# Optimization experiments

Hardware: AMD Instinct MI355X
Metric: run time of the kernel (lower is better)

Reference implementation:

```python
"""Hybrid diffusion / flow-matching backbone: 4 interleaved layers over latent tokens with a context prefix.

Inputs:
  x     (BATCH, SEQ, D_MODEL)      noisy latent tokens, flattened grid (row = t // GRID_W, col = t % GRID_W)
  c     (BATCH, D_MODEL)           per-sample conditioning vector (timestep + pooled condition)
  ctx   (BATCH, CTX_LEN, D_MODEL)  context tokens (no grid, no position)
  c_ctx (D_MODEL,)                 learned constant modulation vector for context tokens
  plus per-layer weights (see setup_inputs).
Output: (BATCH, SEQ, D_MODEL) latent stream after the final RMSNorm.

Layer i uses token mixer (i mod 3): 0 = multi-scale pooling mixer, 1 = grouped-query attention with
qk RMSNorm and 2-D axial rotary, 2 = 2-D neighbourhood attention with a learned relative-position bias.
Every layer is followed by a dense SwiGLU FFN. Context and latent tokens share all layer weights; context
tokens are modulated by c_ctx and read only context tokens; latent queries of the attention mixers attend in
one softmax to their latent keys plus all context keys.
"""
import jax, jax.numpy as jnp
from jax import lax

D_MODEL = 2048
BATCH = 2
SEQ = 4096
DEPTH = 4

GRID_W = 64
CTX_LEN = 256
N_MIXERS = 3
POOL_GROUPS = 4
POOL_WINDOWS = (2, 4, 8, 16)
POOL_GC = D_MODEL // POOL_GROUPS
HEAD_DIM = 128
GQA_HEADS = D_MODEL // HEAD_DIM
GQA_KV_HEADS = 4
GQA_GROUP = GQA_HEADS // GQA_KV_HEADS
Q_BLOCK = 128
ROPE_THETA = 10000.0
ROPE_AXIS_DIM = HEAD_DIM // 2
NAT_HEADS = D_MODEL // HEAD_DIM
NAT_KH = 8
NAT_KW = 16
FFN_HIDDEN = -(-8 * D_MODEL // (3 * 256)) * 256
NORM_EPS = 1e-6


def _rmsnorm(x, g):
    xf = x.astype(jnp.float32)
    y = xf * lax.rsqrt(jnp.mean(xf * xf, axis=-1, keepdims=True) + NORM_EPS)
    return y.astype(x.dtype) * g


def _modulate(h, shift, scale):
    return h * (1 + scale) + shift


def _ada(cvec, w, b):
    return jnp.split(jax.nn.silu(cvec) @ w + b, 6, axis=-1)


def _swiglu(h, w1, w3, w2):
    return (jax.nn.silu(h @ w1) * (h @ w3)) @ w2


def _centred_window_mean(x, w):
    b, n, ch = x.shape
    cs = lax.cumsum(x.astype(jnp.float32), axis=1)
    cs = jnp.concatenate([jnp.zeros((b, 1, ch), jnp.float32), cs], axis=1)
    t = jnp.arange(n)
    lo = jnp.clip(t - w // 2, 0, n)
    hi = jnp.clip(t + w - w // 2, 0, n)
    cnt = (hi - lo).astype(jnp.float32)
    return ((cs[:, hi] - cs[:, lo]) / cnt[None, :, None]).astype(x.dtype)


def _pool_mixer(h, w, ls):
    b, n, _ = h.shape
    g = h.reshape(b, n, POOL_GROUPS, POOL_GC)
    pooled = jnp.stack([_centred_window_mean(g[:, :, k], POOL_WINDOWS[k]) for k in range(POOL_GROUPS)], axis=2) - g
    return jnp.einsum('bngc,gcd->bngd', pooled, w).reshape(b, n, D_MODEL) * ls


def _axial_rope(n):
    t = jnp.arange(n)
    row = (t // GRID_W).astype(jnp.float32)
    col = (t % GRID_W).astype(jnp.float32)
    inv = ROPE_THETA ** (-jnp.arange(0, ROPE_AXIS_DIM, 2, dtype=jnp.float32) / ROPE_AXIS_DIM)
    ang = jnp.concatenate([row[:, None] * inv, col[:, None] * inv], axis=-1)
    return jnp.cos(ang), jnp.sin(ang)


def _apply_rope(x, cos, sin):
    xf = x.astype(jnp.float32).reshape(x.shape[:-1] + (HEAD_DIM // 2, 2))
    x1, x2 = xf[..., 0], xf[..., 1]
    c = cos[None, :, None]
    s = sin[None, :, None]
    y = jnp.stack([x1 * c - x2 * s, x1 * s + x2 * c], axis=-1)
    return y.reshape(x.shape).astype(x.dtype)


def _gqa_attend(q, k, v):
    s = jnp.einsum('bqkgd,bskd->bkgqs', q, k, preferred_element_type=jnp.float32) * (HEAD_DIM ** -0.5)
    p = jax.nn.softmax(s, axis=-1).astype(v.dtype)
    return jnp.einsum('bkgqs,bskd->bqkgd', p, v)


def _gqa_mixer(h_ctx, h_lat, wq, wk, wv, wo, gq, gk, need_ctx):
    def proj(h):
        b, n, _ = h.shape
        q = _rmsnorm((h @ wq).reshape(b, n, GQA_HEADS, HEAD_DIM), gq)
        k = _rmsnorm((h @ wk).reshape(b, n, GQA_KV_HEADS, HEAD_DIM), gk)
        v = (h @ wv).reshape(b, n, GQA_KV_HEADS, HEAD_DIM)
        return q, k, v

    qc, kc, vc = proj(h_ctx)
    ql, kl, vl = proj(h_lat)
    b, n, _ = h_lat.shape
    cos, sin = _axial_rope(n)
    ql = _apply_rope(ql, cos, sin)
    kl = _apply_rope(kl, cos, sin)
    k_all = jnp.concatenate([kc, kl], axis=1)
    v_all = jnp.concatenate([vc, vl], axis=1)
    nb = n // Q_BLOCK
    qb = ql.reshape(b, nb, Q_BLOCK, GQA_KV_HEADS, GQA_GROUP, HEAD_DIM).transpose(1, 0, 2, 3, 4, 5)
    ob = lax.map(lambda q: _gqa_attend(q, k_all, v_all), qb)
    y_lat = ob.transpose(1, 0, 2, 3, 4, 5).reshape(b, n, D_MODEL) @ wo
    y_ctx = None
    if need_ctx:
        bc, nc, _ = h_ctx.shape
        oc = _gqa_attend(qc.reshape(bc, nc, GQA_KV_HEADS, GQA_GROUP, HEAD_DIM), kc, vc)
        y_ctx = oc.reshape(bc, nc, D_MODEL) @ wo
    return y_ctx, y_lat


def _mha_attend(q, k, v):
    s = jnp.einsum('bqhd,bshd->bhqs', q, k, preferred_element_type=jnp.float32) * (HEAD_DIM ** -0.5)
    p = jax.nn.softmax(s, axis=-1).astype(v.dtype)
    return jnp.einsum('bhqs,bshd->bqhd', p, v)


def _nat_mixer(h_ctx, h_lat, wq, wk, wv, wo, rpb, need_ctx):
    def proj(h):
        b, n, _ = h.shape
        return tuple((h @ w).reshape(b, n, NAT_HEADS, HEAD_DIM) for w in (wq, wk, wv))

    qc, kc, vc = proj(h_ctx)
    ql, kl, vl = proj(h_lat)
    b, n, _ = h_lat.shape
    rows = n // GRID_W
    kh = min(NAT_KH, rows)
    kw = NAT_KW
    nk = kh * kw
    qg = ql.reshape(b, rows, GRID_W, NAT_HEADS, HEAD_DIM)
    kg = kl.reshape(b, rows, GRID_W, NAT_HEADS, HEAD_DIM)
    vg = vl.reshape(b, rows, GRID_W, NAT_HEADS, HEAD_DIM)
    cq = jnp.arange(GRID_W)
    cstart = jnp.clip(cq - kw // 2, 0, GRID_W - kw)
    col_idx = cstart[:, None] + jnp.arange(kw)[None, :]
    dc = col_idx - cq[:, None] + (NAT_KW - 1)
    scale = HEAD_DIM ** -0.5

    def row_fn(args):
        r, q_row = args
        rstart = jnp.clip(r - kh // 2, 0, rows - kh)
        kb = lax.dynamic_slice_in_dim(kg, rstart, kh, axis=1)
        vb = lax.dynamic_slice_in_dim(vg, rstart, kh, axis=1)
        kn = jnp.take(kb, col_idx, axis=2).transpose(0, 2, 1, 3, 4, 5).reshape(b, GRID_W, nk, NAT_HEADS, HEAD_DIM)
        vn = jnp.take(vb, col_idx, axis=2).transpose(0, 2, 1, 3, 4, 5).reshape(b, GRID_W, nk, NAT_HEADS, HEAD_DIM)
        dr = rstart + jnp.arange(kh) - r + (NAT_KH - 1)
        bias = rpb[:, dr[None, :, None], dc[:, None, :]].reshape(NAT_HEADS, GRID_W, nk).astype(jnp.float32)
        s_loc = jnp.einsum('bqhd,bqkhd->bhqk', q_row, kn, preferred_element_type=jnp.float32) * scale + bias[None]
        s_ctx = jnp.einsum('bqhd,bshd->bhqs', q_row, kc, preferred_element_type=jnp.float32) * scale
        p = jax.nn.softmax(jnp.concatenate([s_loc, s_ctx], axis=-1), axis=-1).astype(vn.dtype)
        return (jnp.einsum('bhqk,bqkhd->bqhd', p[..., :nk], vn)
                + jnp.einsum('bhqs,bshd->bqhd', p[..., nk:], vc))

    o = lax.map(row_fn, (jnp.arange(rows), qg.transpose(1, 0, 2, 3, 4)))
    y_lat = o.transpose(1, 0, 2, 3, 4).reshape(b, n, D_MODEL) @ wo
    y_ctx = None
    if need_ctx:
        bc, nc, _ = h_ctx.shape
        y_ctx = _mha_attend(qc, kc, vc).reshape(bc, nc, D_MODEL) @ wo
    return y_ctx, y_lat


def setup_inputs(seed: int = 0) -> dict:
    key = jax.random.key(seed)
    ks = iter(jax.random.split(key, 32))

    def nrm(shape, s):
        return jax.random.normal(next(ks), shape, jnp.float32) * s

    n_a = (DEPTH + 2) // 3
    n_b = (DEPTH + 1) // 3
    n_c = DEPTH // 3
    D, F = D_MODEL, FFN_HIDDEN
    return {
        "x": nrm((BATCH, SEQ, D), 1.0),
        "c": nrm((BATCH, D), 1.0),
        "ctx": nrm((BATCH, CTX_LEN, D), 1.0),
        "c_ctx": nrm((D,), 1.0),
        "ada_w": nrm((DEPTH, D, 6 * D), 0.5 * D ** -0.5),
        "ada_b": nrm((DEPTH, 6 * D), 0.02),
        "norm_g": 1.0 + nrm((DEPTH, 2, D), 0.02),
        "ffn_w1": nrm((DEPTH, D, F), D ** -0.5),
        "ffn_w3": nrm((DEPTH, D, F), D ** -0.5),
        "ffn_w2": nrm((DEPTH, F, D), F ** -0.5),
        "pool_w": nrm((n_a, POOL_GROUPS, POOL_GC, POOL_GC), POOL_GC ** -0.5),
        "pool_ls": 1.0 + nrm((n_a, D), 0.1),
        "gqa_wq": nrm((n_b, D, GQA_HEADS * HEAD_DIM), D ** -0.5),
        "gqa_wk": nrm((n_b, D, GQA_KV_HEADS * HEAD_DIM), D ** -0.5),
        "gqa_wv": nrm((n_b, D, GQA_KV_HEADS * HEAD_DIM), D ** -0.5),
        "gqa_wo": nrm((n_b, GQA_HEADS * HEAD_DIM, D), (GQA_HEADS * HEAD_DIM) ** -0.5),
        "gqa_qn": 1.0 + nrm((n_b, HEAD_DIM), 0.02),
        "gqa_kn": 1.0 + nrm((n_b, HEAD_DIM), 0.02),
        "nat_wq": nrm((n_c, D, NAT_HEADS * HEAD_DIM), D ** -0.5),
        "nat_wk": nrm((n_c, D, NAT_HEADS * HEAD_DIM), D ** -0.5),
        "nat_wv": nrm((n_c, D, NAT_HEADS * HEAD_DIM), D ** -0.5),
        "nat_wo": nrm((n_c, NAT_HEADS * HEAD_DIM, D), (NAT_HEADS * HEAD_DIM) ** -0.5),
        "nat_rpb": nrm((n_c, NAT_HEADS, 2 * NAT_KH - 1, 2 * NAT_KW - 1), 0.5),
        "final_g": 1.0 + nrm((D,), 0.02),
    }


def reference(x, c, ctx, c_ctx, ada_w, ada_b, norm_g, ffn_w1, ffn_w3, ffn_w2, pool_w, pool_ls,
              gqa_wq, gqa_wk, gqa_wv, gqa_wo, gqa_qn, gqa_kn,
              nat_wq, nat_wk, nat_wv, nat_wo, nat_rpb, final_g):
    xl, xc = x, ctx
    for i in range(DEPTH):
        kind, j = i % N_MIXERS, i // N_MIXERS
        need_ctx = i < DEPTH - 1
        sh1l, sc1l, g1l, sh2l, sc2l, g2l = [m[:, None, :] for m in _ada(c, ada_w[i], ada_b[i])]
        sh1c, sc1c, g1c, sh2c, sc2c, g2c = _ada(c_ctx, ada_w[i], ada_b[i])
        hl = _modulate(_rmsnorm(xl, norm_g[i, 0]), sh1l, sc1l)
        hc = _modulate(_rmsnorm(xc, norm_g[i, 0]), sh1c, sc1c)
        if kind == 0:
            yl = _pool_mixer(hl, pool_w[j], pool_ls[j])
            yc = _pool_mixer(hc, pool_w[j], pool_ls[j]) if need_ctx else None
        elif kind == 1:
            yc, yl = _gqa_mixer(hc, hl, gqa_wq[j], gqa_wk[j], gqa_wv[j], gqa_wo[j], gqa_qn[j], gqa_kn[j], need_ctx)
        else:
            yc, yl = _nat_mixer(hc, hl, nat_wq[j], nat_wk[j], nat_wv[j], nat_wo[j], nat_rpb[j], need_ctx)
        xl = xl + g1l * yl
        hl = _modulate(_rmsnorm(xl, norm_g[i, 1]), sh2l, sc2l)
        xl = xl + g2l * _swiglu(hl, ffn_w1[i], ffn_w3[i], ffn_w2[i])
        if need_ctx:
            xc = xc + g1c * yc
            hc = _modulate(_rmsnorm(xc, norm_g[i, 1]), sh2c, sc2c)
            xc = xc + g2c * _swiglu(hc, ffn_w1[i], ffn_w3[i], ffn_w2[i])
    return _rmsnorm(xl, final_g)
```

## Files before the change

kernel.hip:

```cpp
#include <hip/hip_runtime.h>
#include <cstdio>
#include <cstdint>

#ifndef EN
#define EN 0xffff
#endif
#ifndef MK_ONE_LAUNCH
#define MK_ONE_LAUNCH 1
#endif

constexpr int DM = 2048, NB = 2, SEQ = 4096, CTXL = 256, RB = SEQ + CTXL, MROWS = NB * RB, FF = 5632, HD = 128, NH = 16, KVH = 4, DEPTH = 4;
constexpr int PTILES = RB / 256;
constexpr float NORM_EPS = 1e-6f;
static_assert(RB % 256 == 0 && MROWS == 8704, "row layout");

#define GAS __attribute__((address_space(1)))
#define LAS __attribute__((address_space(3)))
typedef unsigned short bf16_t;
typedef float f32x4 __attribute__((ext_vector_type(4)));
typedef float f32x2 __attribute__((ext_vector_type(2)));
typedef unsigned u32x4 __attribute__((ext_vector_type(4)));
typedef unsigned u32x2 __attribute__((ext_vector_type(2)));
typedef short bf16x8 __attribute__((ext_vector_type(8)));
typedef _Float16 h16x2 __attribute__((ext_vector_type(2)));
// ... 32 lines not shown
        const long L = (long)i * G + c; if (L >= nwg) return false;
        int wgid = (int)L; { const int q = nwg / NXCD, r = nwg % NXCD, xcd = wgid % NXCD, off = wgid / NXCD; wgid = (xcd < r ? xcd * (q + 1) : r * (q + 1) + (xcd - r) * q) + off; }
        const int nig = WGM * nN, gid = wgid / nig, fm = gid * WGM, gsz = (nM - fm) < WGM ? (nM - fm) : WGM;
        u.pm = fm + ((wgid % nig) % gsz); u.pn = (wgid % nig) / gsz; u.srow = 0; u.kh = -1; return true;
    }
    __device__ __forceinline__ void a_ready(const Unit&) const {}
    __device__ __forceinline__ void done(const Unit&) const {}
};
struct LatOrder {
    static constexpr bool SPLIT = false;
    int nN, nwg, G, c;
    __host__ __device__ void init(int N, int G_, int c_) { nN = N / BM; nwg = 32 * nN; G = G_; c = c_; }
    __host__ __device__ bool next(int i, Unit& u) const {
        const long L = (long)i * G + c; if (L >= nwg) return false;
        int wgid = (int)L; { const int q = nwg / NXCD, r = nwg % NXCD, xcd = wgid % NXCD, off = wgid / NXCD; wgid = (xcd < r ? xcd * (q + 1) : r * (q + 1) + (xcd - r) * q) + off; }
        const int nig = WGM * nN, gid = wgid / nig, fm = gid * WGM;
        const int p = fm + ((wgid % nig) % WGM); u.pn = (wgid % nig) / WGM; u.pm = p + 1 + (p >= 16 ? 1 : 0); u.srow = (p >> 4) * RB + (p & 15) * 16; u.kh = -1; return true;
    }
    __device__ __forceinline__ void a_ready(const Unit&) const {}
    __device__ __forceinline__ void done(const Unit&) const {}
};
template <size_t XOFF, size_t FOFF> struct LatOrderSplit {
    static constexpr bool SPLIT = true;
    int nN, nwg, G, c, full, R; GAS unsigned char* wsb; unsigned gen; static constexpr size_t xoff = XOFF, foff = FOFF;
    __device__ __forceinline__ void init(int N, int G_, int c_) { nN = N / BM; nwg = 32 * nN; G = G_; c = c_; gen = 1u; R = nwg % G; if (R > 0 && 2 * R <= G && R % NXCD == 0) full = nwg - R; else { full = nwg; R = 0; } }
    __device__ __forceinline__ bool next(int i, Unit& u) const {
        const long L = (long)i * G + c; int wgid, kh = -1;
        if (L < full) wgid = (int)L;
        else { if (R == 0 || L >= full + 2 * R) return false; const int t = (int)(L - full); kh = t >= R ? 1 : 0; wgid = full + (t >= R ? t - R : t); }
        { const int q = nwg / NXCD, r = nwg % NXCD, xcd = wgid % NXCD, off = wgid / NXCD; wgid = (xcd < r ? xcd * (q + 1) : r * (q + 1) + (xcd - r) * q) + off; }
        const int nig = WGM * nN, gid = wgid / nig, fm = gid * WGM;
        const int p = fm + ((wgid % nig) % WGM); u.pn = (wgid % nig) / WGM; u.pm = p + 1 + (p >= 16 ? 1 : 0); u.srow = (p >> 4) * RB + (p & 15) * 16; u.kh = kh; return true;
    }
    __device__ __forceinline__ void a_ready(const Unit&) const {}
    __device__ __forceinline__ void done(const Unit&) const {}
};


__device__ __forceinline__ float rstd_of(float ss) { return __builtin_amdgcn_rsqf(ss * (1.0f / DM) + NORM_EPS); }
__device__ __forceinline__ void atomic_add_f32(gf32* p, float v) { (void)__builtin_amdgcn_global_atomic_fadd_f32(p, v); }

struct EpiRes {
    static constexpr bool PERM = true, AFTER_DRAIN = false;
    const gh16* base; gh16* out; const gf32* ada_l; int chunk; const gf32* ls;
    gb16* An; const gf32* gnext; const gf32* ada_n; int sc_chunk; gf32* stats;
    __device__ __forceinline__ void prefetch(const Unit&, PG8_LAS float*, int, int, int) const {}
    __device__ __forceinline__ void operator()(const f32x4 (&acc)[2][2][4][2], const Unit& u, int wr, int wc, int fr, int fq, const PG8_LAS float*) const {
        const int vec = (u.pm % PTILES == 0) ? 2 : (u.pm / PTILES);
// ... 231 lines not shown
    static constexpr bool PERM = true, AFTER_DRAIN = false;
    gb16* U; const gf32* stats; const gf32* bias;
    __device__ __forceinline__ void prefetch(const Unit& u, PG8_LAS float* area, int lane, int wr, int wc) const {
        asm volatile("" : "+v"(lane));
        const int vec = (u.pm % PTILES == 0) ? 2 : (u.pm / PTILES);
        const gf32* sp = stats + u.pm * BM + wr * 64 + lane;
        __builtin_amdgcn_global_load_lds((const GAS unsigned*)sp, (PG8_LAS unsigned*)area, 4, 0, 0);
        __builtin_amdgcn_global_load_lds((const GAS unsigned*)(sp + HALF), (PG8_LAS unsigned*)(area + 64), 4, 0, 0);
        __builtin_amdgcn_global_load_lds((const GAS unsigned*)(bias + (size_t)vec * (2 * FF) + u.pn * BM + (lane >> 5) * HALF + wc * 32 + (lane & 31)), (PG8_LAS unsigned*)(area + 128), 4, 0, 0);
    }
    __device__ __forceinline__ void operator()(const f32x4 (&acc)[2][2][4][2], const Unit& u, int wr, int wc, int fr, int fq, const PG8_LAS float* area, int aim = 3, int flip = 0) const {
        asm volatile("" : "+v"(fr), "+v"(fq));
        const int row0 = u.pm * BM + wr * 64 + fr;
        const int col0 = u.pn * HALF + wc * 32 + 8 * fq;
        const f32x4 bg0 = *(const PG8_LAS f32x4*)(area + 128 + 8 * fq), bg1 = *(const PG8_LAS f32x4*)(area + 128 + 8 * fq + 4), bu0 = *(const PG8_LAS f32x4*)(area + 160 + 8 * fq), bu1 = *(const PG8_LAS f32x4*)(area + 160 + 8 * fq + 4);
#pragma unroll
        for (int ai = 0; ai < 2; ++ai) { if (!((aim >> ai) & 1)) continue;
#pragma unroll
            for (int m = 0; m < 4; ++m) { const int h = ai ^ flip; const int row = row0 + h * HALF + m * 16; const float rs = rstd_of(area[h * 64 + m * 16 + fr]); gb16* rowp = U + (size_t)row * FF + col0;
                const f32x4 g0 = acc[ai][0][m][0] * rs + bg0, g1 = acc[ai][0][m][1] * rs + bg1, u0 = acc[ai][1][m][0] * rs + bu0, u1 = acc[ai][1][m][1] * rs + bu1;
                u32x4 w; w.x = silu_mul_pk((f32x2){g0[0], g0[1]}, (f32x2){u0[0], u0[1]}); w.y = silu_mul_pk((f32x2){g0[2], g0[3]}, (f32x2){u0[2], u0[3]});
                w.z = silu_mul_pk((f32x2){g1[0], g1[1]}, (f32x2){u1[0], u1[1]}); w.w = silu_mul_pk((f32x2){g1[2], g1[3]}, (f32x2){u1[2], u1[3]});
                *(gu32x4*)rowp = w; } }
    }
    __device__ __forceinline__ void strip(const f32x4 (&accS)[2], const Unit& u, int wr, int wc, int fr, int fq) const {
        asm volatile("" : "+v"(fr), "+v"(fq));
        const int row = u.srow + fr, c0 = wc * 32 + 8 * fq + 4 * wr; const float rs = rstd_of(stats[row]);
        const gf32* bp = bias + (size_t)2 * (2 * FF) + u.pn * BM + c0;
        const f32x4 g = accS[0] * rs + *(const gf32x4*)bp, up = accS[1] * rs + *(const gf32x4*)(bp + HALF);
        u32x2 w; w.x = silu_mul_pk((f32x2){g[0], g[1]}, (f32x2){up[0], up[1]}); w.y = silu_mul_pk((f32x2){g[2], g[3]}, (f32x2){up[2], up[3]});
        *(gu32x2*)(U + (size_t)row * FF + u.pn * HALF + c0) = w;
    }
};

template <class Epi, class Sched, bool ALIGN_EPI = false, bool SP2 = false>
__device__ __forceinline__ void gemm_phase(PG8_LAS unsigned char* lds, PG8_LAS unsigned char* pf, const Gemm g, const Sched& S, const Epi& E, int wv) {
    const int tid = tid_here(wv), wid = wv, lane = tid & 63, wr = wid >> 2, wc = wid & 3, fr = lane & 15, fq = lane >> 4;
    const int K = g.K, nt = K / BK, lda = g.lda;
    unsigned voffA[2], voffB[2];
#pragma unroll
    for (int i = 0; i < 2; ++i) { int R, C; stage_rc(tid * 16 + i * 8192, R, C); const int Rb = Epi::PERM ? ((R & ~31) + perm32(R & 31)) : R;
        voffA[i] = (unsigned)(R * lda + C) * 2u; voffB[i] = (unsigned)(Rb * K + C) * 2u; }
    const size_t kstep = (size_t)(BK * 2);
    const size_t hstepA = (size_t)HALF * lda * 2, hstepB = (size_t)HALF * K * 2;
    const size_t tstepA = 2 * hstepA, tstepB = 2 * hstepB;
    const unsigned ldsw = (unsigned)wid * 1024u;
    const int aoff = lds_byte(wr * 64 + fr, fq * 8), boff = lds_byte(wc * 32 + fr, fq * 8);
#define PG8_SA(b, h) (((b) * 2 + (h)) * HTB)
#define PG8_SB(b, h) ((4 + (b) * 2 + (h)) * HTB)
#define PG8_STAGE(bufoff, gbase, voff) do { _Pragma("unroll") for (int _i = 0; _i < 2; ++_i) \
        __builtin_amdgcn_global_load_lds((const GAS unsigned*)((const GAS char*)(gbase) + (voff)[_i]), (PG8_LAS unsigned*)(lds + (bufoff) + ldsw + _i * 8192), 16, 0, 0); } while (0)
#define PG8_LDA(dst, b, h) do { _Pragma("unroll") for (int m = 0; m < 4; ++m) _Pragma("unroll") for (int k = 0; k < 2; ++k) dst[m][k] = *(const PG8_LAS bf16x8*)(lds + PG8_SA(b, h) + aoff + m * 2048 + k * 1024); } while (0)
#define PG8_LDB(dst, b, h) do { _Pragma("unroll") for (int n = 0; n < 2; ++n) _Pragma("unroll") for (int k = 0; k < 2; ++k) dst[n][k] = *(const PG8_LAS bf16x8*)(lds + PG8_SB(b, h) + boff + n * 2048 + k * 1024); } while (0)
#define PG8_MMA(ai, bj, At, Bt) do { __builtin_amdgcn_s_setprio(1); _Pragma("unroll") for (int m = 0; m < 4; ++m) _Pragma("unroll") for (int n = 0; n < 2; ++n) _Pragma("unroll") for (int k = 0; k < 2; ++k) \
// ... 67 lines not shown
            PG8_WAIT_V(6); PG8_BAR; PG8_MMA(1, 1, At, B1); PG8_BAR;
            PG8_LDB(B0, 1, 0); PG8_SCHED; PG8_LDA(At, 1, 0); PG8_STAGE(PG8_SA(0, 1), a2 + hstepA, voffA);
            PG8_WAIT_L(8); PG8_BAR; PG8_WAIT_L(0); PG8_MMA(0, 0, At, B0); PG8_BAR; PG8_SCHED;
            PG8_LDB(B1, 1, 1); PG8_STAGE(PG8_SB(1, 0), b3, voffB);
            PG8_BAR; PG8_WAIT_L(0); PG8_MMA(0, 1, At, B1); PG8_BAR;
            PG8_LDA(At, 1, 1); PG8_STAGE(PG8_SA(1, 0), a3, voffA);
            PG8_BAR; PG8_WAIT_L(0); PG8_MMA(1, 0, At, B0); PG8_BAR; PG8_SCHED;
            PG8_STAGE(PG8_SB(1, 1), b3 + hstepB, voffB);
            PG8_WAIT_V(6); PG8_BAR; PG8_MMA(1, 1, At, B1); PG8_BAR;
            }
        }
        if constexpr (ALIGN_EPI) { if (wr == 0) PG8_BAR; }
        if constexpr (Sched::SPLIT) {
            int aim = 3, flip = 0;
            if (cur.kh >= 0) {
                const int kh = cur.kh, pair = S.c % S.R;
                const __amdgpu_buffer_rsrc_t rw = __builtin_amdgcn_make_buffer_rsrc((void*)(unsigned char*)(S.wsb + S.xoff + (size_t)(pair * 2 + (1 - kh)) * 131072), 0, 131072, 0x00020000);
                const __amdgpu_buffer_rsrc_t rr = __builtin_amdgcn_make_buffer_rsrc((void*)(unsigned char*)(S.wsb + S.xoff + (size_t)(pair * 2 + kh) * 131072), 0, 131072, 0x00020000);
                int tl = tid; asm volatile("" : "+v"(tl)); const int vo = tl * 16;
#pragma unroll
                for (int j = 0; j < 16; ++j) __builtin_amdgcn_raw_buffer_store_b128(__builtin_bit_cast(u32x4, acc[1][j >> 3][(j >> 1) & 3][j & 1]), rw, vo, j * 8192, 16);
                PG8_WAIT_V(0); PG8_BAR;
                if (tl == 0) { (void)__hip_atomic_fetch_add(&((unsigned*)(S.wsb + S.foff))[(pair * 2 + kh) * 16], 1u, __ATOMIC_RELAXED, __HIP_MEMORY_SCOPE_AGENT);
                    unsigned sp = 0; while (__hip_atomic_load(&((unsigned*)(S.wsb + S.foff))[(pair * 2 + (1 - kh)) * 16], __ATOMIC_RELAXED, __HIP_MEMORY_SCOPE_AGENT) < S.gen) { __builtin_amdgcn_s_sleep(1); if (++sp > (1u << 22)) break; } }
                PG8_BAR;
#pragma unroll
                for (int j = 0; j < 16; ++j) acc[0][j >> 3][(j >> 1) & 3][j & 1] += __builtin_bit_cast(f32x4, __builtin_amdgcn_raw_buffer_load_b128(rr, vo, j * 8192, 16));
                aim = 1; flip = kh;
            }
            E(acc, cur, wr, wc, fr, fq, (const PG8_LAS float*)(pf + par * 8192 + wid * 1024), aim, flip); S.done(cur);
        } else
        if constexpr (!Epi::AFTER_DRAIN) { E(acc, cur, wr, wc, fr, fq, (const PG8_LAS float*)(pf + par * 8192 + wid * 1024)); S.done(cur); }
        if (!has_next) break;
#pragma unroll
        for (int a = 0; a < 2; ++a)
#pragma unroll
            for (int b = 0; b < 2; ++b)
#pragma unroll
                for (int m = 0; m < 4; ++m)
#pragma unroll
                    for (int n = 0; n < 2; ++n) acc[a][b][m][n] = (f32x4){0.f, 0.f, 0.f, 0.f};
        cur = nxt; cA = nA; cB = nB; if constexpr (Sched::SPLIT) hsA = cur.kh > 0 ? -(long)hstepA : (long)hstepA; ++ui; par ^= 1;
        E.prefetch(cur, (PG8_LAS float*)(pf + par * 8192 + wid * 1024), lane, wr, wc);
        if constexpr (ALIGN_EPI) { if (wr == 1) PG8_BAR; }
    }
    PG8_WAIT_V(0);
    if constexpr (!ALIGN_EPI) { if (wr == 0) PG8_BAR; }
// ... 18 lines not shown
    const int tid = tid_here(wv), wid = wv, lane = tid & 63, wr = wid >> 2, wc = wid & 3, fr = lane & 15, fq = lane >> 4;
    const int K = g.K, nt = K / BK, lda = g.lda;
    unsigned voffA[2], voffB[2], voffS;
#pragma unroll
    for (int i = 0; i < 2; ++i) { int R, C; stage_rc(tid * 16 + i * 8192, R, C); const int Rb = Epi::PERM ? ((R & ~31) + perm32(R & 31)) : R;
        voffA[i] = (unsigned)(R * lda + C) * 2u; voffB[i] = (unsigned)(Rb * K + C) * 2u; }
    { const int d = wid * 64 + lane, P = d >> 2, sub = d & 3, r = P >> 3, c = (P & 7) ^ (r & 7); voffS = (unsigned)(r * lda + c * 8 + sub * 2) * 2u; }
    const size_t kstep = (size_t)(BK * 2);
    const size_t hstepA = (size_t)HALF * lda * 2, hstepB = (size_t)HALF * K * 2;
    const size_t tstepA = 2 * hstepA, tstepB = 2 * hstepB;
    const unsigned ldsw = (unsigned)wid * 1024u, ldss = (unsigned)wid * 256u;
    const int aoff = lds_byte(wr * 64 + fr, fq * 8), boff = lds_byte(wc * 32 + fr, fq * 8);
#define PG8_SA(b, h) (((b) * 2 + (h)) * HTB)
#define PG8_SB(b, h) ((4 + (b) * 2 + (h)) * HTB)
#define PG8_STAGE(bufoff, gbase, voff) do { _Pragma("unroll") for (int _i = 0; _i < 2; ++_i) \
        __builtin_amdgcn_global_load_lds((const GAS unsigned*)((const GAS char*)(gbase) + (voff)[_i]), (PG8_LAS unsigned*)(lds + (bufoff) + ldsw + _i * 8192), 16, 0, 0); } while (0)
#define PG8_STAGE_S(b, gbase) __builtin_amdgcn_global_load_lds((const GAS unsigned*)((const GAS char*)(gbase) + voffS), (PG8_LAS unsigned*)(slds + (b) * 2048 + ldss), 4, 0, 0)
#define PG8_LDA(dst, b, h) do { _Pragma("unroll") for (int m = 0; m < 4; ++m) _Pragma("unroll") for (int k = 0; k < 2; ++k) dst[m][k] = *(const PG8_LAS bf16x8*)(lds + PG8_SA(b, h) + aoff + m * 2048 + k * 1024); } while (0)
#define PG8_LDB(dst, b, h) do { _Pragma("unroll") for (int n = 0; n < 2; ++n) _Pragma("unroll") for (int k = 0; k < 2; ++k) dst[n][k] = *(const PG8_LAS bf16x8*)(lds + PG8_SB(b, h) + boff + n * 2048 + k * 1024); } while (0)
#define PG8_LDS_S(dst, b) do { int _l = lane; asm volatile("" : "+v"(_l)); const int _fr = _l & 15, _fq = _l >> 4, _s0 = _fr * 128 + ((_fq ^ (_fr & 7)) << 4), _s1 = _fr * 128 + (((4 + _fq) ^ (_fr & 7)) << 4);        \
        dst[0] = *(const PG8_LAS bf16x8*)(slds + (b) * 2048 + _s0); dst[1] = *(const PG8_LAS bf16x8*)(slds + (b) * 2048 + _s1); } while (0)
#define PG8_MMA(ai, bj, At, Bt) do { __builtin_amdgcn_s_setprio(1); _Pragma("unroll") for (int m = 0; m < 4; ++m) _Pragma("unroll") for (int n = 0; n < 2; ++n) _Pragma("unroll") for (int k = 0; k < 2; ++k) \
        acc[ai][bj][m][n] = __builtin_amdgcn_mfma_f32_16x16x32_bf16(Bt[n][k], At[m][k], acc[ai][bj][m][n], 0, 0, 0); __builtin_amdgcn_s_setprio(0); } while (0)
#define PG8_MMA_S() do { __builtin_amdgcn_s_setprio(1); if (wr == 0) { _Pragma("unroll") for (int k = 0; k < 2; ++k) { accS[0] = __builtin_amdgcn_mfma_f32_16x16x32_bf16(B0[0][k], As[k], accS[0], 0, 0, 0); accS[1] = __builtin_amdgcn_mfma_f32_16x16x32_bf16(B1[0][k], As[k], accS[1], 0, 0, 0); } } \
        else { _Pragma("unroll") for (int k = 0; k < 2; ++k) { accS[0] = __builtin_amdgcn_mfma_f32_16x16x32_bf16(B0[1][k], As[k], accS[0], 0, 0, 0); accS[1] = __builtin_amdgcn_mfma_f32_16x16x32_bf16(B1[1][k], As[k], accS[1], 0, 0, 0); } } __builtin_amdgcn_s_setprio(0); } while (0)
#define PG8_WAIT_V(n) asm volatile("s_waitcnt vmcnt(" #n ")" ::: "memory")
#define PG8_WAIT_L(n) asm volatile("s_waitcnt lgkmcnt(" #n ")" ::: "memory")
#define PG8_BAR __builtin_amdgcn_s_barrier()
#define PG8_SCHED __builtin_amdgcn_sched_barrier(0)
#define PG8_KOFF(u) ((Sched::SPLIT && (u).kh > 0) ? (size_t)K : (size_t)0)
#define PG8_ABASE(u) ((const GAS char*)g.A + (size_t)(u).pm * tstepA + (size_t)((u).pn / g.a_tpg) * (size_t)K * 2 + PG8_KOFF(u))
#define PG8_BBASE(u) ((const GAS char*)g.Bt + (size_t)(u).pn * tstepB + PG8_KOFF(u))
#define PG8_SBASE(u) ((const GAS char*)g.A + (size_t)(u).srow * (size_t)lda * 2 + (size_t)((u).pn / g.a_tpg) * (size_t)K * 2 + PG8_KOFF(u))
#define PG8_HS (Sched::SPLIT ? hsA : (long)hstepA)
    Unit cur, nxt; int ui = 0;
    if (!S.next(0, cur)) return;
    f32x4 acc[2][2][4][2]; f32x4 accS[2];
#pragma unroll
    for (int a = 0; a < 2; ++a)
#pragma unroll
        for (int b = 0; b < 2; ++b)
#pragma unroll
            for (int m = 0; m < 4; ++m)
#pragma unroll
                for (int n = 0; n < 2; ++n) acc[a][b][m][n] = (f32x4){0.f, 0.f, 0.f, 0.f};
    accS[0] = (f32x4){0.f, 0.f, 0.f, 0.f}; accS[1] = (f32x4){0.f, 0.f, 0.f, 0.f};
    bf16x8 At[4][2], B0[2][2], B1[2][2], As[2];
    const GAS char* cA = PG8_ABASE(cur); const GAS char* cB = PG8_BBASE(cur); const GAS char* cS = PG8_SBASE(cur);
    long hsA = (long)hstepA;
    if constexpr (Sched::SPLIT) { if (cur.kh > 0) { cA += hstepA; hsA = -(long)hstepA; } }
    int par = 0;
    E.prefetch(cur, (PG8_LAS float*)(pf + wid * 1024), lane, wr, wc);
    PG8_STAGE(PG8_SB(0, 0), cB, voffB); PG8_STAGE(PG8_SB(0, 1), cB + hstepB, voffB); PG8_STAGE(PG8_SA(0, 0), cA, voffA); PG8_STAGE(PG8_SA(0, 1), cA + PG8_HS, voffA); PG8_STAGE_S(0, cS);
    if (wr == 1) PG8_BAR;
    PG8_WAIT_V(3); PG8_BAR;
    PG8_STAGE(PG8_SB(1, 0), cB + kstep, voffB); PG8_STAGE(PG8_SA(1, 0), cA + kstep, voffA); PG8_STAGE(PG8_SB(1, 1), cB + hstepB + kstep, voffB);
    PG8_WAIT_V(6); PG8_BAR;
    for (;;) {
        const bool has_next = S.next(ui + 1, nxt);
        const GAS char* nA = has_next ? PG8_ABASE(nxt) : cA; const GAS char* nB = has_next ? PG8_BBASE(nxt) : cB; const GAS char* nS = has_next ? PG8_SBASE(nxt) : cS;
        if constexpr (Sched::SPLIT) { if (has_next && nxt.kh > 0) nA += hstepA; }
        int ntu = nt; if constexpr (Sched::SPLIT) { if (cur.kh >= 0) ntu = nt >> 1; }
        for (int t = 0; t < ntu; t += 2) {
            const bool last = (t == ntu - 2);
            const GAS char* a1 = cA + (size_t)(t + 1) * kstep; const GAS char* s1 = cS + (size_t)(t + 1) * kstep;
            const GAS char* a2 = last ? nA : cA + (size_t)(t + 2) * kstep; const GAS char* b2 = last ? nB : cB + (size_t)(t + 2) * kstep; const GAS char* s2 = last ? nS : cS + (size_t)(t + 2) * kstep;
            const GAS char* a3 = a2 + kstep; const GAS char* b3 = b2 + kstep;
            PG8_LDB(B0, 0, 0); PG8_LDB(B1, 0, 1); PG8_SCHED; PG8_LDA(At, 0, 0); PG8_STAGE(PG8_SA(1, 1), a1 + PG8_HS, voffA); PG8_STAGE_S(1, s1);
            PG8_WAIT_V(9); PG8_WAIT_L(0); PG8_BAR; PG8_MMA(0, 0, At, B0); PG8_MMA(0, 1, At, B1); PG8_BAR; PG8_SCHED;
            PG8_LDA(At, 0, 1); PG8_LDS_S(As, 0); PG8_STAGE(PG8_SB(0, 0), b2, voffB); PG8_STAGE(PG8_SB(0, 1), b2 + hstepB, voffB); PG8_STAGE(PG8_SA(0, 0), a2, voffA);
            PG8_WAIT_V(9); PG8_WAIT_L(0); PG8_BAR; PG8_MMA(1, 0, At, B0); PG8_MMA(1, 1, At, B1); PG8_MMA_S(); PG8_BAR; PG8_SCHED;
            PG8_LDB(B0, 1, 0); PG8_LDB(B1, 1, 1); PG8_SCHED; PG8_LDA(At, 1, 0); PG8_STAGE(PG8_SA(0, 1), a2 + (Sched::SPLIT ? ((last && has_next) ? (nxt.kh > 0 ? -(long)hstepA : (long)hstepA) : hsA) : (long)hstepA), voffA); PG8_STAGE_S(0, s2);
            PG8_WAIT_V(9); PG8_WAIT_L(0); PG8_BAR; PG8_MMA(0, 0, At, B0); PG8_MMA(0, 1, At, B1); PG8_BAR; PG8_SCHED;
            PG8_LDA(At, 1, 1); PG8_LDS_S(As, 1); PG8_STAGE(PG8_SB(1, 0), b3, voffB); PG8_STAGE(PG8_SB(1, 1), b3 + hstepB, voffB); PG8_STAGE(PG8_SA(1, 0), a3, voffA);
            PG8_WAIT_V(9); PG8_WAIT_L(0); PG8_BAR; PG8_MMA(1, 0, At, B0); PG8_MMA(1, 1, At, B1); PG8_MMA_S(); PG8_BAR; PG8_SCHED;
        }
        if (wr == 0) PG8_BAR;
        if constexpr (Sched::SPLIT) {
            int aim = 3, flip = 0;
            if (cur.kh >= 0) {
                const int kh = cur.kh, pair = S.c % S.R;
                const __amdgpu_buffer_rsrc_t rw = __builtin_amdgcn_make_buffer_rsrc((void*)(unsigned char*)(S.wsb + S.xoff + (size_t)(pair * 2 + (1 - kh)) * 147456), 0, 147456, 0x00020000);
                const __amdgpu_buffer_rsrc_t rr = __builtin_amdgcn_make_buffer_rsrc((void*)(unsigned char*)(S.wsb + S.xoff + (size_t)(pair * 2 + kh) * 147456), 0, 147456, 0x00020000);
                int tl = tid; asm volatile("" : "+v"(tl)); const int vo = tl * 16;
#pragma unroll
                for (int j = 0; j < 16; ++j) __builtin_amdgcn_raw_buffer_store_b128(__builtin_bit_cast(u32x4, acc[1][j >> 3][(j >> 1) & 3][j & 1]), rw, vo, j * 8192, 16);
                __builtin_amdgcn_raw_buffer_store_b128(__builtin_bit_cast(u32x4, accS[0]), rw, vo, 16 * 8192, 16); __builtin_amdgcn_raw_buffer_store_b128(__builtin_bit_cast(u32x4, accS[1]), rw, vo, 17 * 8192, 16);
                PG8_WAIT_V(0); PG8_BAR;
                if (tl == 0) { (void)__hip_atomic_fetch_add(&((unsigned*)(S.wsb + S.foff))[(pair * 2 + kh) * 16], 1u, __ATOMIC_RELAXED, __HIP_MEMORY_SCOPE_AGENT);
                    unsigned sp = 0; while (__hip_atomic_load(&((unsigned*)(S.wsb + S.foff))[(pair * 2 + (1 - kh)) * 16], __ATOMIC_RELAXED, __HIP_MEMORY_SCOPE_AGENT) < S.gen) { __builtin_amdgcn_s_sleep(1); if (++sp > (1u << 22)) break; } }
                PG8_BAR;
#pragma unroll
                for (int j = 0; j < 16; ++j) acc[0][j >> 3][(j >> 1) & 3][j & 1] += __builtin_bit_cast(f32x4, __builtin_amdgcn_raw_buffer_load_b128(rr, vo, j * 8192, 16));
                accS[0] += __builtin_bit_cast(f32x4, __builtin_amdgcn_raw_buffer_load_b128(rr, vo, 16 * 8192, 16)); accS[1] += __builtin_bit_cast(f32x4, __builtin_amdgcn_raw_buffer_load_b128(rr, vo, 17 * 8192, 16));
                aim = 1; flip = kh;
            }
            E(acc, cur, wr, wc, fr, fq, (const PG8_LAS float*)(pf + par * 8192 + wid * 1024), aim, flip); if (cur.kh <= 0) E.strip(accS, cur, wr, wc, fr, fq);
        } else {
        E(acc, cur, wr, wc, fr, fq, (const PG8_LAS float*)(pf + par * 8192 + wid * 1024)); E.strip(accS, cur, wr, wc, fr, fq); }
        if (!has_next) break;
#pragma unroll
        for (int a = 0; a < 2; ++a)
#pragma unroll
            for (int b = 0; b < 2; ++b)
#pragma unroll
                for (int m = 0; m < 4; ++m)
#pragma unroll
                    for (int n = 0; n < 2; ++n) acc[a][b][m][n] = (f32x4){0.f, 0.f, 0.f, 0.f};
        accS[0] = (f32x4){0.f, 0.f, 0.f, 0.f}; accS[1] = (f32x4){0.f, 0.f, 0.f, 0.f};
        cur = nxt; cA = nA; cB = nB; cS = nS; if constexpr (Sched::SPLIT) hsA = cur.kh > 0 ? -(long)hstepA : (long)hstepA; ++ui; par ^= 1;
        E.prefetch(cur, (PG8_LAS float*)(pf + par * 8192 + wid * 1024), lane, wr, wc);
        if (wr == 1) PG8_BAR;
    }
// ... 598 lines not shown
#define PH_BEGIN(gp) if (lo <= (gp) && (gp) < hi) { if (!first) xcd_barrier(bar, tid_here(F.wave)); first = false; F.bid = blockIdx.x; asm volatile("" : "+s"(F.ws), "+s"(F.G), "+s"(F.vcu), "+s"(F.bid), "+s"(F.wave)); F.tid = tid_here(F.wave); F.lane = F.tid & 63;
#define PH_END }
    constexpr bool AL = true, SP = true;

    PH_BEGIN(0) if (EN & 1) p0a_prologue(F); PH_END
    PH_BEGIN(1) if (EN & 1) p0b_prologue(F); PH_END

    for (int layer = 0; layer < DEPTH; ++layer) {
        const int kind = layer % 3, j = layer / 3, gp0 = 2 + 8 * layer;
        const bool need_ctx = layer < DEPTH - 1;
        const gf32* ada_l = WSF(WS_ADA) + (size_t)layer * 3 * 6 * DM;
        gf32* st1 = WSF(WS_STATS) + (size_t)(2 * layer) * MROWS;
        gf32* st2 = st1 + MROWS;
        if (kind == 0) {
            PH_BEGIN(gp0 + 1) if (EN & 4) phase_pool(F, st1, !need_ctx, layer); PH_END
            PH_BEGIN(gp0 + 2) if (EN & 8) {
                pg8::Gemm g{WSB(WS_PO), WSB(WS_PW) + (size_t)j * DM * 512, MROWS, DM, 512, DM, 2};
                pg8::EpiRes E{WSH(WS_XS), WSH(WS_XS), ada_l, 2, inp(F, I_POOLLS) + (size_t)j * DM, WSB(WS_H), inp(F, I_NORMG) + (size_t)(layer * 2 + 1) * DM, ada_l, 4, st2};
                pg8::LatOrder S; S.init(DM, F.G, F.bid);
                if (need_ctx) pg8::gemm_phase_strip<pg8::EpiRes, pg8::LatOrder>(F.lds, F.lds + STRIP_OFF, F.lds + PF_OFF, g, S, E, F.wave);
                else pg8::gemm_phase<pg8::EpiRes, pg8::LatOrder, AL, SP>(F.lds, F.lds + PF_OFF, g, S, E, F.wave); } PH_END
        } else if (kind == 1) {
            PH_BEGIN(gp0 + 1) if (EN & 16) {
                pg8::Gemm g{WSB(WS_H), WSB(WS_GQKV), MROWS, 3072, DM, DM, 1 << 20}; typedef pg8::LatOrderSplit<WS_U, WS_CTL + CTL_SPLIT_FLAGS2> SplitQKV; SplitQKV S; S.init(3072, F.G, F.bid); S.wsb = F.ws; S.gen = 2u;
                pg8::EpiQKV<true> E{WSB(WS_Q), WSB(WS_K), WSB(WS_V), 2048, 512, DM, 512, st1, WSF(WS_BQKV), 6144, 1.0f, inp(F, I_GKN), WSF(WS_ROPE), (LAS float*)(F.lds + XK_OFF)};
                pg8::gemm_phase_strip<pg8::EpiQKV<true>, SplitQKV>(F.lds, F.lds + STRIP_OFF, F.lds + PF_OFF, g, S, E, F.wave); } PH_END
            PH_BEGIN(gp0 + 3) if (EN & 64) phase_attn_gqa(F, (char*)lds); PH_END
        } else {
            PH_BEGIN(gp0 + 1) if (EN & 256) {
                pg8::Gemm g{WSB(WS_H), WSB(WS_NQKV), MROWS, 6144, DM, DM, 1 << 20}; pg8::LatOrder S; S.init(6144, F.G, F.bid);
                pg8::EpiQKV<true> E{WSB(WS_Q), WSB(WS_K), WSB(WS_V), 2048, 2048, DM, DM, st1, WSF(WS_BQKV) + 3 * 6144, 6144, att::QSCALE, nullptr, nullptr, nullptr};
                pg8::gemm_phase_strip<pg8::EpiQKV<true>, pg8::LatOrder>(F.lds, F.lds + STRIP_OFF, F.lds + PF_OFF, g, S, E, F.wave); } PH_END
            PH_BEGIN(gp0 + 3) if (EN & 512) phase_attn_nat(F, (char*)lds); PH_END
        }
        if (kind != 0) {
            PH_BEGIN(gp0 + 4) if (EN & 128) {
                pg8::Gemm g{WSB(WS_PO), kind == 1 ? WSB(WS_GWO) : WSB(WS_NWO), MROWS, DM, DM, DM, 1 << 20}; pg8::LatOrder S; S.init(DM, F.G, F.bid);
                pg8::EpiRes E{WSH(WS_XS), WSH(WS_XS), ada_l, 2, nullptr, WSB(WS_H), inp(F, I_NORMG) + (size_t)(layer * 2 + 1) * DM, ada_l, 4, st2};
                pg8::gemm_phase_strip<pg8::EpiRes, pg8::LatOrder>(F.lds, F.lds + STRIP_OFF, F.lds + PF_OFF, g, S, E, F.wave); } PH_END
        }
        PH_BEGIN(gp0 + 6) if (EN & 2048) {
            pg8::Gemm g{WSB(WS_H), WSB(WS_W13) + (size_t)layer * 2 * FF * DM, MROWS, 2 * FF, DM, DM, 1 << 20};
            pg8::EpiSwiGLU E{WSB(WS_U), st2, WSF(WS_BUP) + (size_t)layer * 3 * 2 * FF};
            if (need_ctx) {
                typedef pg8::LatOrderSplit<WS_Q, WS_CTL + CTL_SPLIT_FLAGS2> SplitUpC; SplitUpC S; S.init(2 * FF, F.G, F.bid); S.wsb = F.ws; S.gen = layer == 0 ? 1u : layer == 1 ? 3u : 4u;
                pg8::gemm_phase_strip<pg8::EpiSwiGLU, SplitUpC>(F.lds, F.lds + STRIP_OFF, F.lds + PF_OFF, g, S, E, F.wave); }
            else { typedef pg8::LatOrderSplit<WS_PO, WS_CTL + CTL_SPLIT_FLAGS> SplitUp; SplitUp S; S.init(2 * FF, F.G, F.bid); S.wsb = F.ws;
                pg8::gemm_phase<pg8::EpiSwiGLU, SplitUp, AL, SP>(F.lds, F.lds + PF_OFF, g, S, E, F.wave); } } PH_END
        if (need_ctx) {
            PH_BEGIN(gp0 + 7) if (EN & 4096) {
                pg8::Gemm g{WSB(WS_U), WSB(WS_W2) + (size_t)layer * DM * FF, MROWS, DM, FF, FF, 1 << 20}; pg8::LatOrder S; S.init(DM, F.G, F.bid);
                pg8::EpiRes E{WSH(WS_XS), WSH(WS_XS), ada_l, 5, nullptr, (layer + 1) % 3 == 0 ? (gb16*)nullptr : WSB(WS_H)  , inp(F, I_NORMG) + (size_t)((layer + 1) * 2) * DM, ada_l + (size_t)3 * 6 * DM, 1, st2 + MROWS};
                pg8::gemm_phase_strip<pg8::EpiRes, pg8::LatOrder>(F.lds, F.lds + STRIP_OFF, F.lds + PF_OFF, g, S, E, F.wave); } PH_END
        } else {
            PH_BEGIN(gp0 + 7) if (EN & 4096) {
                pg8::Gemm g{WSB(WS_U), WSB(WS_W2) + (size_t)layer * DM * FF, MROWS, DM, FF, FF, 1 << 20}; pg8::LatOrder S; S.init(DM, F.G, F.bid);
                if (F.G == 256) {
                    pg8::EpiFinal E{WSH(WS_XS), ada_l, 5, WSF(WS_STATS) + (size_t)8 * MROWS, inp(F, I_FINALG), F.out, (unsigned*)(ws + WS_CTL + CTL_FINAL_CNT)};
                    pg8::gemm_phase<pg8::EpiFinal, pg8::LatOrder, AL, SP>(F.lds, F.lds + PF_OFF, g, S, E, F.wave);
                } else {
                pg8::EpiRes E{WSH(WS_XS), WSH(WS_XS), ada_l, 5, nullptr, nullptr, nullptr, nullptr, 1, nullptr};
                pg8::gemm_phase<pg8::EpiRes, pg8::LatOrder, AL, SP>(F.lds, F.lds + PF_OFF, g, S, E, F.wave); } } PH_END
        }
    }
    if (F.G != 256) { PH_BEGIN(34) if (EN & 8192) phase_final(F); PH_END }
#undef PH_BEGIN
#undef PH_END
}

// ... 37 lines not shown
```

Measured before the change: 3.157 ms.

## Use static tile order for context-layer up-projection and hoist strip-MMA wave branch

Result: faster. 3.079 ms (-2.5%).

```diff
diff --git a/kernel.hip b/kernel.hip
--- a/kernel.hip
+++ b/kernel.hip
@@ -78,8 +78,8 @@
 };
 template <size_t XOFF, size_t FOFF> struct LatOrderSplit {
     static constexpr bool SPLIT = true;
-    int nN, nwg, G, c, full, R; GAS unsigned char* wsb; unsigned gen; static constexpr size_t xoff = XOFF, foff = FOFF;
-    __device__ __forceinline__ void init(int N, int G_, int c_) { nN = N / BM; nwg = 32 * nN; G = G_; c = c_; gen = 1u; R = nwg % G; if (R > 0 && 2 * R <= G && R % NXCD == 0) full = nwg - R; else { full = nwg; R = 0; } }
+    int nN, nwg, G, c, full, R; GAS unsigned char* wsb; static constexpr size_t xoff = XOFF, foff = FOFF;
+    __device__ __forceinline__ void init(int N, int G_, int c_) { nN = N / BM; nwg = 32 * nN; G = G_; c = c_; R = nwg % G; if (R > 0 && 2 * R <= G && R % NXCD == 0) full = nwg - R; else { full = nwg; R = 0; } }
     __device__ __forceinline__ bool next(int i, Unit& u) const {
         const long L = (long)i * G + c; int wgid, kh = -1;
         if (L < full) wgid = (int)L;
@@ -357,14 +357,6 @@
                 u32x4 w; w.x = silu_mul_pk((f32x2){g0[0], g0[1]}, (f32x2){u0[0], u0[1]}); w.y = silu_mul_pk((f32x2){g0[2], g0[3]}, (f32x2){u0[2], u0[3]});
                 w.z = silu_mul_pk((f32x2){g1[0], g1[1]}, (f32x2){u1[0], u1[1]}); w.w = silu_mul_pk((f32x2){g1[2], g1[3]}, (f32x2){u1[2], u1[3]});
                 *(gu32x4*)rowp = w; } }
-    }
-    __device__ __forceinline__ void strip(const f32x4 (&accS)[2], const Unit& u, int wr, int wc, int fr, int fq) const {
-        asm volatile("" : "+v"(fr), "+v"(fq));
-        const int row = u.srow + fr, c0 = wc * 32 + 8 * fq + 4 * wr; const float rs = rstd_of(stats[row]);
-        const gf32* bp = bias + (size_t)2 * (2 * FF) + u.pn * BM + c0;
-        const f32x4 g = accS[0] * rs + *(const gf32x4*)bp, up = accS[1] * rs + *(const gf32x4*)(bp + HALF);
-        u32x2 w; w.x = silu_mul_pk((f32x2){g[0], g[1]}, (f32x2){up[0], up[1]}); w.y = silu_mul_pk((f32x2){g[2], g[3]}, (f32x2){up[2], up[3]});
-        *(gu32x2*)(U + (size_t)row * FF + u.pn * HALF + c0) = w;
     }
 };
 
@@ -478,7 +470,7 @@
                 for (int j = 0; j < 16; ++j) __builtin_amdgcn_raw_buffer_store_b128(__builtin_bit_cast(u32x4, acc[1][j >> 3][(j >> 1) & 3][j & 1]), rw, vo, j * 8192, 16);
                 PG8_WAIT_V(0); PG8_BAR;
                 if (tl == 0) { (void)__hip_atomic_fetch_add(&((unsigned*)(S.wsb + S.foff))[(pair * 2 + kh) * 16], 1u, __ATOMIC_RELAXED, __HIP_MEMORY_SCOPE_AGENT);
-                    unsigned sp = 0; while (__hip_atomic_load(&((unsigned*)(S.wsb + S.foff))[(pair * 2 + (1 - kh)) * 16], __ATOMIC_RELAXED, __HIP_MEMORY_SCOPE_AGENT) < S.gen) { __builtin_amdgcn_s_sleep(1); if (++sp > (1u << 22)) break; } }
+                    unsigned sp = 0; while (__hip_atomic_load(&((unsigned*)(S.wsb + S.foff))[(pair * 2 + (1 - kh)) * 16], __ATOMIC_RELAXED, __HIP_MEMORY_SCOPE_AGENT) == 0u) { __builtin_amdgcn_s_sleep(1); if (++sp > (1u << 22)) break; } }
                 PG8_BAR;
 #pragma unroll
                 for (int j = 0; j < 16; ++j) acc[0][j >> 3][(j >> 1) & 3][j & 1] += __builtin_bit_cast(f32x4, __builtin_amdgcn_raw_buffer_load_b128(rr, vo, j * 8192, 16));
@@ -543,8 +535,7 @@
         dst[0] = *(const PG8_LAS bf16x8*)(slds + (b) * 2048 + _s0); dst[1] = *(const PG8_LAS bf16x8*)(slds + (b) * 2048 + _s1); } while (0)
 #define PG8_MMA(ai, bj, At, Bt) do { __builtin_amdgcn_s_setprio(1); _Pragma("unroll") for (int m = 0; m < 4; ++m) _Pragma("unroll") for (int n = 0; n < 2; ++n) _Pragma("unroll") for (int k = 0; k < 2; ++k) \
         acc[ai][bj][m][n] = __builtin_amdgcn_mfma_f32_16x16x32_bf16(Bt[n][k], At[m][k], acc[ai][bj][m][n], 0, 0, 0); __builtin_amdgcn_s_setprio(0); } while (0)
-#define PG8_MMA_S() do { __builtin_amdgcn_s_setprio(1); if (wr == 0) { _Pragma("unroll") for (int k = 0; k < 2; ++k) { accS[0] = __builtin_amdgcn_mfma_f32_16x16x32_bf16(B0[0][k], As[k], accS[0], 0, 0, 0); accS[1] = __builtin_amdgcn_mfma_f32_16x16x32_bf16(B1[0][k], As[k], accS[1], 0, 0, 0); } } \
-        else { _Pragma("unroll") for (int k = 0; k < 2; ++k) { accS[0] = __builtin_amdgcn_mfma_f32_16x16x32_bf16(B0[1][k], As[k], accS[0], 0, 0, 0); accS[1] = __builtin_amdgcn_mfma_f32_16x16x32_bf16(B1[1][k], As[k], accS[1], 0, 0, 0); } } __builtin_amdgcn_s_setprio(0); } while (0)
+#define PG8_MMA_S(WR) do { __builtin_amdgcn_s_setprio(1); _Pragma("unroll") for (int k = 0; k < 2; ++k) { accS[0] = __builtin_amdgcn_mfma_f32_16x16x32_bf16(B0[WR][k], As[k], accS[0], 0, 0, 0); accS[1] = __builtin_amdgcn_mfma_f32_16x16x32_bf16(B1[WR][k], As[k], accS[1], 0, 0, 0); } __builtin_amdgcn_s_setprio(0); } while (0)
 #define PG8_WAIT_V(n) asm volatile("s_waitcnt vmcnt(" #n ")" ::: "memory")
 #define PG8_WAIT_L(n) asm volatile("s_waitcnt lgkmcnt(" #n ")" ::: "memory")
 #define PG8_BAR __builtin_amdgcn_s_barrier()
@@ -582,20 +573,21 @@
         const GAS char* nA = has_next ? PG8_ABASE(nxt) : cA; const GAS char* nB = has_next ? PG8_BBASE(nxt) : cB; const GAS char* nS = has_next ? PG8_SBASE(nxt) : cS;
         if constexpr (Sched::SPLIT) { if (has_next && nxt.kh > 0) nA += hstepA; }
         int ntu = nt; if constexpr (Sched::SPLIT) { if (cur.kh >= 0) ntu = nt >> 1; }
-        for (int t = 0; t < ntu; t += 2) {
-            const bool last = (t == ntu - 2);
-            const GAS char* a1 = cA + (size_t)(t + 1) * kstep; const GAS char* s1 = cS + (size_t)(t + 1) * kstep;
-            const GAS char* a2 = last ? nA : cA + (size_t)(t + 2) * kstep; const GAS char* b2 = last ? nB : cB + (size_t)(t + 2) * kstep; const GAS char* s2 = last ? nS : cS + (size_t)(t + 2) * kstep;
-            const GAS char* a3 = a2 + kstep; const GAS char* b3 = b2 + kstep;
-            PG8_LDB(B0, 0, 0); PG8_LDB(B1, 0, 1); PG8_SCHED; PG8_LDA(At, 0, 0); PG8_STAGE(PG8_SA(1, 1), a1 + PG8_HS, voffA); PG8_STAGE_S(1, s1);
-            PG8_WAIT_V(9); PG8_WAIT_L(0); PG8_BAR; PG8_MMA(0, 0, At, B0); PG8_MMA(0, 1, At, B1); PG8_BAR; PG8_SCHED;
-            PG8_LDA(At, 0, 1); PG8_LDS_S(As, 0); PG8_STAGE(PG8_SB(0, 0), b2, voffB); PG8_STAGE(PG8_SB(0, 1), b2 + hstepB, voffB); PG8_STAGE(PG8_SA(0, 0), a2, voffA);
-            PG8_WAIT_V(9); PG8_WAIT_L(0); PG8_BAR; PG8_MMA(1, 0, At, B0); PG8_MMA(1, 1, At, B1); PG8_MMA_S(); PG8_BAR; PG8_SCHED;
-            PG8_LDB(B0, 1, 0); PG8_LDB(B1, 1, 1); PG8_SCHED; PG8_LDA(At, 1, 0); PG8_STAGE(PG8_SA(0, 1), a2 + (Sched::SPLIT ? ((last && has_next) ? (nxt.kh > 0 ? -(long)hstepA : (long)hstepA) : hsA) : (long)hstepA), voffA); PG8_STAGE_S(0, s2);
-            PG8_WAIT_V(9); PG8_WAIT_L(0); PG8_BAR; PG8_MMA(0, 0, At, B0); PG8_MMA(0, 1, At, B1); PG8_BAR; PG8_SCHED;
-            PG8_LDA(At, 1, 1); PG8_LDS_S(As, 1); PG8_STAGE(PG8_SB(1, 0), b3, voffB); PG8_STAGE(PG8_SB(1, 1), b3 + hstepB, voffB); PG8_STAGE(PG8_SA(1, 0), a3, voffA);
-            PG8_WAIT_V(9); PG8_WAIT_L(0); PG8_BAR; PG8_MMA(1, 0, At, B0); PG8_MMA(1, 1, At, B1); PG8_MMA_S(); PG8_BAR; PG8_SCHED;
-        }
+#define PG8_KLOOP(WR) for (int t = 0; t < ntu; t += 2) { \
+            const bool last = (t == ntu - 2); \
+            const GAS char* a1 = cA + (size_t)(t + 1) * kstep; const GAS char* s1 = cS + (size_t)(t + 1) * kstep; \
+            const GAS char* a2 = last ? nA : cA + (size_t)(t + 2) * kstep; const GAS char* b2 = last ? nB : cB + (size_t)(t + 2) * kstep; const GAS char* s2 = last ? nS : cS + (size_t)(t + 2) * kstep; \
+            const GAS char* a3 = a2 + kstep; const GAS char* b3 = b2 + kstep; \
+            PG8_LDB(B0, 0, 0); PG8_LDB(B1, 0, 1); PG8_SCHED; PG8_LDA(At, 0, 0); PG8_STAGE(PG8_SA(1, 1), a1 + PG8_HS, voffA); PG8_STAGE_S(1, s1); \
+            PG8_WAIT_V(9); PG8_WAIT_L(0); PG8_BAR; PG8_MMA(0, 0, At, B0); PG8_MMA(0, 1, At, B1); PG8_BAR; PG8_SCHED; \
+            PG8_LDA(At, 0, 1); PG8_LDS_S(As, 0); PG8_STAGE(PG8_SB(0, 0), b2, voffB); PG8_STAGE(PG8_SB(0, 1), b2 + hstepB, voffB); PG8_STAGE(PG8_SA(0, 0), a2, voffA); \
+            PG8_WAIT_V(9); PG8_WAIT_L(0); PG8_BAR; PG8_MMA(1, 0, At, B0); PG8_MMA(1, 1, At, B1); PG8_MMA_S(WR); PG8_BAR; PG8_SCHED; \
+            PG8_LDB(B0, 1, 0); PG8_LDB(B1, 1, 1); PG8_SCHED; PG8_LDA(At, 1, 0); PG8_STAGE(PG8_SA(0, 1), a2 + (Sched::SPLIT ? ((last && has_next) ? (nxt.kh > 0 ? -(long)hstepA : (long)hstepA) : hsA) : (long)hstepA), voffA); PG8_STAGE_S(0, s2); \
+            PG8_WAIT_V(9); PG8_WAIT_L(0); PG8_BAR; PG8_MMA(0, 0, At, B0); PG8_MMA(0, 1, At, B1); PG8_BAR; PG8_SCHED; \
+            PG8_LDA(At, 1, 1); PG8_LDS_S(As, 1); PG8_STAGE(PG8_SB(1, 0), b3, voffB); PG8_STAGE(PG8_SB(1, 1), b3 + hstepB, voffB); PG8_STAGE(PG8_SA(1, 0), a3, voffA); \
+            PG8_WAIT_V(9); PG8_WAIT_L(0); PG8_BAR; PG8_MMA(1, 0, At, B0); PG8_MMA(1, 1, At, B1); PG8_MMA_S(WR); PG8_BAR; PG8_SCHED; }
+        if (wr == 0) { PG8_KLOOP(0) } else { PG8_KLOOP(1) }
+#undef PG8_KLOOP
         if (wr == 0) PG8_BAR;
         if constexpr (Sched::SPLIT) {
             int aim = 3, flip = 0;
@@ -609,7 +601,7 @@
                 __builtin_amdgcn_raw_buffer_store_b128(__builtin_bit_cast(u32x4, accS[0]), rw, vo, 16 * 8192, 16); __builtin_amdgcn_raw_buffer_store_b128(__builtin_bit_cast(u32x4, accS[1]), rw, vo, 17 * 8192, 16);
                 PG8_WAIT_V(0); PG8_BAR;
                 if (tl == 0) { (void)__hip_atomic_fetch_add(&((unsigned*)(S.wsb + S.foff))[(pair * 2 + kh) * 16], 1u, __ATOMIC_RELAXED, __HIP_MEMORY_SCOPE_AGENT);
-                    unsigned sp = 0; while (__hip_atomic_load(&((unsigned*)(S.wsb + S.foff))[(pair * 2 + (1 - kh)) * 16], __ATOMIC_RELAXED, __HIP_MEMORY_SCOPE_AGENT) < S.gen) { __builtin_amdgcn_s_sleep(1); if (++sp > (1u << 22)) break; } }
+                    unsigned sp = 0; while (__hip_atomic_load(&((unsigned*)(S.wsb + S.foff))[(pair * 2 + (1 - kh)) * 16], __ATOMIC_RELAXED, __HIP_MEMORY_SCOPE_AGENT) == 0u) { __builtin_amdgcn_s_sleep(1); if (++sp > (1u << 22)) break; } }
                 PG8_BAR;
 #pragma unroll
                 for (int j = 0; j < 16; ++j) acc[0][j >> 3][(j >> 1) & 3][j & 1] += __builtin_bit_cast(f32x4, __builtin_amdgcn_raw_buffer_load_b128(rr, vo, j * 8192, 16));
@@ -1254,7 +1246,7 @@
                 else pg8::gemm_phase<pg8::EpiRes, pg8::LatOrder, AL, SP>(F.lds, F.lds + PF_OFF, g, S, E, F.wave); } PH_END
         } else if (kind == 1) {
             PH_BEGIN(gp0 + 1) if (EN & 16) {
-                pg8::Gemm g{WSB(WS_H), WSB(WS_GQKV), MROWS, 3072, DM, DM, 1 << 20}; typedef pg8::LatOrderSplit<WS_U, WS_CTL + CTL_SPLIT_FLAGS2> SplitQKV; SplitQKV S; S.init(3072, F.G, F.bid); S.wsb = F.ws; S.gen = 2u;
+                pg8::Gemm g{WSB(WS_H), WSB(WS_GQKV), MROWS, 3072, DM, DM, 1 << 20}; typedef pg8::LatOrderSplit<WS_U, WS_CTL + CTL_SPLIT_FLAGS2> SplitQKV; SplitQKV S; S.init(3072, F.G, F.bid); S.wsb = F.ws;
                 pg8::EpiQKV<true> E{WSB(WS_Q), WSB(WS_K), WSB(WS_V), 2048, 512, DM, 512, st1, WSF(WS_BQKV), 6144, 1.0f, inp(F, I_GKN), WSF(WS_ROPE), (LAS float*)(F.lds + XK_OFF)};
                 pg8::gemm_phase_strip<pg8::EpiQKV<true>, SplitQKV>(F.lds, F.lds + STRIP_OFF, F.lds + PF_OFF, g, S, E, F.wave); } PH_END
             PH_BEGIN(gp0 + 3) if (EN & 64) phase_attn_gqa(F, (char*)lds); PH_END
@@ -1274,9 +1266,7 @@
         PH_BEGIN(gp0 + 6) if (EN & 2048) {
             pg8::Gemm g{WSB(WS_H), WSB(WS_W13) + (size_t)layer * 2 * FF * DM, MROWS, 2 * FF, DM, DM, 1 << 20};
             pg8::EpiSwiGLU E{WSB(WS_U), st2, WSF(WS_BUP) + (size_t)layer * 3 * 2 * FF};
-            if (need_ctx) {
-                typedef pg8::LatOrderSplit<WS_Q, WS_CTL + CTL_SPLIT_FLAGS2> SplitUpC; SplitUpC S; S.init(2 * FF, F.G, F.bid); S.wsb = F.ws; S.gen = layer == 0 ? 1u : layer == 1 ? 3u : 4u;
-                pg8::gemm_phase_strip<pg8::EpiSwiGLU, SplitUpC>(F.lds, F.lds + STRIP_OFF, F.lds + PF_OFF, g, S, E, F.wave); }
+            if (need_ctx) { pg8::StaticOrder S; S.init(MROWS, 2 * FF, F.G, F.bid); pg8::gemm_phase<pg8::EpiSwiGLU, pg8::StaticOrder, AL, SP>(F.lds, F.lds + PF_OFF, g, S, E, F.wave); }
             else { typedef pg8::LatOrderSplit<WS_PO, WS_CTL + CTL_SPLIT_FLAGS> SplitUp; SplitUp S; S.init(2 * FF, F.G, F.bid); S.wsb = F.ws;
                 pg8::gemm_phase<pg8::EpiSwiGLU, SplitUp, AL, SP>(F.lds, F.lds + PF_OFF, g, S, E, F.wave); } } PH_END
         if (need_ctx) {
```
